# Kernel tuning notes

Hardware: AMD Instinct MI355X
Metric: run time of the kernel (lower is better)

## Reference

```python
"""One inference step (DEPTH layers) of a hybrid decoder whose token mixers run in parallel branches.

Layer: x -> RMSNorm -> ONE combined input projection whose columns are split into
  [q | k | v] for stick-breaking attention (16 heads x 64), [u] for the multi-scale
  pooling mixer (4 channel groups x 256), and [g_attn | g_pool] per-channel gate logits (D_MODEL each).
  Branch A: per-head QK-norm, stick-breaking attention (no softmax, no positions, strictly causal,
            learned per-head logit offset), heads projected to D_MODEL.
  Branch B: causal trailing-window means (windows 2,4,8,16 per group) minus the token, per-group
            linear map into D_MODEL/4 channels each (-> D_MODEL), learned per-channel scale.
  merged = sigmoid(g_attn) * A + sigmoid(g_pool) * B ; x = x + merged @ w_out
  x = x + SwiGLU(RMSNorm(x)).

Inputs:
  x_prompt   (BATCH, SEQ, D_MODEL)           positions 0..SEQ-1
  x_sample   (DEC_BATCH, DEC_SEQ, D_MODEL)   positions PAST_LEN..PAST_LEN+DEC_SEQ-1
  cache_k    (DEPTH, N_POOL_PAGES, PAGE_SIZE, N_HEADS, HEAD_DIM)  paged post-QK-norm keys
  cache_v    (DEPTH, N_POOL_PAGES, PAGE_SIZE, N_HEADS, HEAD_DIM)  paged values
  state_pool (DEPTH, DEC_BATCH, POOL_STATE, POOL_WIDTH)            last 15 pooling-input rows
  page_table (DEC_BATCH, PAST_LEN // PAGE_SIZE) int32
  weights (leading DEPTH axis).
Output tuple:
  y_prompt       (BATCH, SEQ, D_MODEL)
  y_sample       (DEC_BATCH, DEC_SEQ, D_MODEL)
  k_prompt_new   (DEPTH, BATCH, SEQ, N_HEADS, HEAD_DIM)
  v_prompt_new   (DEPTH, BATCH, SEQ, N_HEADS, HEAD_DIM)
  pool_prompt_new(DEPTH, BATCH, POOL_STATE, POOL_WIDTH)
  k_sample_new   (DEPTH, DEC_BATCH, DEC_SEQ, N_HEADS, HEAD_DIM)
  v_sample_new   (DEPTH, DEC_BATCH, DEC_SEQ, N_HEADS, HEAD_DIM)
  pool_sample_new(DEPTH, DEC_BATCH, POOL_STATE, POOL_WIDTH)
"""
import jax, jax.numpy as jnp
from jax import lax

D_MODEL = 2048
BATCH = 2
SEQ = 4096
DEPTH = 1
DEC_BATCH = 8
DEC_SEQ = 4
PAST_LEN = 16384
PAGE_SIZE = 128

N_HEADS = 16
HEAD_DIM = 64
ATTN_WIDTH = N_HEADS * HEAD_DIM
POOL_WINDOWS = (2, 4, 8, 16)
POOL_GROUPS = len(POOL_WINDOWS)
POOL_WIDTH = D_MODEL // 2
POOL_GROUP_CH = POOL_WIDTH // POOL_GROUPS
POOL_OUT_CH = D_MODEL // POOL_GROUPS
POOL_STATE = max(POOL_WINDOWS) - 1
D_FF = ((8 * D_MODEL // 3 + 255) // 256) * 256
IN_COLS = 3 * ATTN_WIDTH + POOL_WIDTH + 2 * D_MODEL
Q_BLOCK = 128
RMS_EPS = 1e-6
SB_BIAS_HI = -5.0
SB_BIAS_LO = -10.0


def rms_norm(x, g):
    xf = x.astype(jnp.float32)
    xf = xf * lax.rsqrt(jnp.mean(xf * xf, axis=-1, keepdims=True) + RMS_EPS)
    return xf.astype(x.dtype) * g


def in_proj(x, norm_g, w_in, q_g, k_g):
    b, t = x.shape[:2]
    h = rms_norm(x, norm_g) @ w_in
    cuts = [ATTN_WIDTH, 2 * ATTN_WIDTH, 3 * ATTN_WIDTH, 3 * ATTN_WIDTH + POOL_WIDTH,
            3 * ATTN_WIDTH + POOL_WIDTH + D_MODEL]
    q, k, v, u, g_attn, g_pool = jnp.split(h, cuts, axis=-1)
    q = rms_norm(q.reshape(b, t, N_HEADS, HEAD_DIM), q_g)
    k = rms_norm(k.reshape(b, t, N_HEADS, HEAD_DIM), k_g)
    v = v.reshape(b, t, N_HEADS, HEAD_DIM)
    return q, k, v, u, g_attn, g_pool


def stick_breaking(q, k, v, sb_bias, q_pos, k_pos):
    z = jnp.einsum('bthd,bshd->bhts', q.astype(jnp.float32), k.astype(jnp.float32)) * (HEAD_DIM ** -0.5)
    z = z + sb_bias.astype(jnp.float32)[None, :, None, None]
    causal = k_pos[None, :] < q_pos[:, None]
    log_keep = jnp.where(causal, jax.nn.log_sigmoid(-z), 0.0)
    after = lax.cumsum(log_keep, axis=3, reverse=True) - log_keep
    log_a = jnp.where(causal, jax.nn.log_sigmoid(z) + after, -jnp.inf)
    a = jnp.exp(log_a).astype(v.dtype)
    return jnp.einsum('bhts,bshd->bthd', a, v)


def stick_breaking_blocked(q, k, v, sb_bias):
    b, s = q.shape[:2]
    nb = s // Q_BLOCK
    pos = jnp.arange(s, dtype=jnp.int32)
    q_blocks = q.reshape(b, nb, Q_BLOCK, N_HEADS, HEAD_DIM).swapaxes(0, 1)
    p_blocks = pos.reshape(nb, Q_BLOCK)
    out = lax.map(lambda qp: stick_breaking(qp[0], k, v, sb_bias, qp[1], pos), (q_blocks, p_blocks))
    return out.swapaxes(0, 1).reshape(b, s, N_HEADS, HEAD_DIM)


def pool_branch(u_ext, pos, w_pool, pool_scale):
    b = u_ext.shape[0]
    t = pos.shape[0]
    uf = u_ext.astype(jnp.float32)
    cs = jnp.concatenate([jnp.zeros((b, 1, POOL_WIDTH), jnp.float32), jnp.cumsum(uf, axis=1)], axis=1)
    u_new = uf[:, POOL_STATE:]
    groups = []
    for g, w in enumerate(POOL_WINDOWS):
        lo, hi = g * POOL_GROUP_CH, (g + 1) * POOL_GROUP_CH
        win_sum = cs[:, POOL_STATE + 1:, lo:hi] - cs[:, POOL_STATE + 1 - w:POOL_STATE + 1 - w + t, lo:hi]
        cnt = jnp.minimum(w, pos + 1).astype(jnp.float32)[None, :, None]
        groups.append(win_sum / cnt - u_new[..., lo:hi])
    p = jnp.stack(groups, axis=2).astype(u_ext.dtype)
    out = jnp.einsum('btgc,gce->btge', p, w_pool).reshape(b, t, D_MODEL)
    return out * pool_scale


def merge_and_ffn(x, o_attn, o_pool, g_attn, g_pool, w_attn_proj, w_out, norm2_g, w_gate_up, w_down):
    b, t = x.shape[:2]
    a = o_attn.reshape(b, t, ATTN_WIDTH) @ w_attn_proj
    mixed = jax.nn.sigmoid(g_attn) * a + jax.nn.sigmoid(g_pool) * o_pool
    h = x + mixed @ w_out
    gate, up = jnp.split(rms_norm(h, norm2_g) @ w_gate_up, 2, axis=-1)
    return h + (jax.nn.silu(gate) * up) @ w_down


def setup_inputs(seed: int = 0) -> dict:
    key = jax.random.key(seed)
    ks = jax.random.split(key, 20)
    n_pages = PAST_LEN // PAGE_SIZE
    n_used = DEC_BATCH * n_pages
    n_pool = n_used + (n_used + 3) // 4
    f32 = jnp.float32

    def nrm(k, shape, scale=1.0):
        return jax.random.normal(k, shape, f32) * scale

    page_table = jax.random.permutation(ks[5], n_pool)[:n_used].reshape(DEC_BATCH, n_pages).astype(jnp.int32)
    sb_bias = jnp.broadcast_to(jnp.linspace(SB_BIAS_HI, SB_BIAS_LO, N_HEADS, dtype=f32), (DEPTH, N_HEADS)) \
        + nrm(ks[17], (DEPTH, N_HEADS), 0.1)
    return {
        "x_prompt": nrm(ks[0], (BATCH, SEQ, D_MODEL)),
        "x_sample": nrm(ks[1], (DEC_BATCH, DEC_SEQ, D_MODEL)),
        "cache_k": nrm(ks[2], (DEPTH, n_pool, PAGE_SIZE, N_HEADS, HEAD_DIM)),
        "cache_v": nrm(ks[3], (DEPTH, n_pool, PAGE_SIZE, N_HEADS, HEAD_DIM)),
        "state_pool": nrm(ks[4], (DEPTH, DEC_BATCH, POOL_STATE, POOL_WIDTH)),
        "page_table": page_table,
        "norm1_g": 1.0 + nrm(ks[6], (DEPTH, D_MODEL), 0.1),
        "w_in": nrm(ks[7], (DEPTH, D_MODEL, IN_COLS), D_MODEL ** -0.5),
        "q_norm_g": 1.0 + nrm(ks[8], (DEPTH, HEAD_DIM), 0.1),
        "k_norm_g": 1.0 + nrm(ks[9], (DEPTH, HEAD_DIM), 0.1),
        "sb_bias": sb_bias,
        "w_attn_proj": nrm(ks[10], (DEPTH, ATTN_WIDTH, D_MODEL), ATTN_WIDTH ** -0.5),
        "w_pool": nrm(ks[11], (DEPTH, POOL_GROUPS, POOL_GROUP_CH, POOL_OUT_CH), POOL_GROUP_CH ** -0.5),
        "pool_scale": 1.0 + nrm(ks[12], (DEPTH, D_MODEL), 0.1),
        "w_out": nrm(ks[13], (DEPTH, D_MODEL, D_MODEL), D_MODEL ** -0.5),
        "norm2_g": 1.0 + nrm(ks[14], (DEPTH, D_MODEL), 0.1),
        "w_gate_up": nrm(ks[15], (DEPTH, D_MODEL, 2 * D_FF), D_MODEL ** -0.5),
        "w_down": nrm(ks[16], (DEPTH, D_FF, D_MODEL), D_FF ** -0.5),
    }


def reference(x_prompt, x_sample, cache_k, cache_v, state_pool, page_table, norm1_g, w_in,
              q_norm_g, k_norm_g, sb_bias, w_attn_proj, w_pool, pool_scale, w_out, norm2_g, w_gate_up, w_down):
    b_p, seq = x_prompt.shape[:2]
    b_s, t_s = x_sample.shape[:2]
    n_pages = page_table.shape[1]
    past_len = n_pages * cache_k.shape[2]
    pos_p = jnp.arange(seq, dtype=jnp.int32)
    pos_s = past_len + jnp.arange(t_s, dtype=jnp.int32)
    k_pos_s = jnp.arange(past_len + t_s, dtype=jnp.int32)

    xp, xs = x_prompt, x_sample
    kp_l, vp_l, up_l, ks_l, vs_l, us_l = [], [], [], [], [], []
    for l in range(DEPTH):
        q, k, v, u, ga, gb = in_proj(xp, norm1_g[l], w_in[l], q_norm_g[l], k_norm_g[l])
        o_attn = stick_breaking_blocked(q, k, v, sb_bias[l])
        u_ext = jnp.concatenate([jnp.zeros((b_p, POOL_STATE, POOL_WIDTH), u.dtype), u], axis=1)
        o_pool = pool_branch(u_ext, pos_p, w_pool[l], pool_scale[l])
        kp_l.append(k)
        vp_l.append(v)
        up_l.append(u_ext[:, -POOL_STATE:])
        xp = merge_and_ffn(xp, o_attn, o_pool, ga, gb, w_attn_proj[l], w_out[l], norm2_g[l],
                           w_gate_up[l], w_down[l])

        q, k, v, u, ga, gb = in_proj(xs, norm1_g[l], w_in[l], q_norm_g[l], k_norm_g[l])
        k_past = cache_k[l][page_table].reshape(b_s, past_len, N_HEADS, HEAD_DIM)
        v_past = cache_v[l][page_table].reshape(b_s, past_len, N_HEADS, HEAD_DIM)
        k_all = jnp.concatenate([k_past, k], axis=1)
        v_all = jnp.concatenate([v_past, v], axis=1)
        o_attn = stick_breaking(q, k_all, v_all, sb_bias[l], pos_s, k_pos_s)
        u_ext = jnp.concatenate([state_pool[l], u], axis=1)
        o_pool = pool_branch(u_ext, pos_s, w_pool[l], pool_scale[l])
        ks_l.append(k)
        vs_l.append(v)
        us_l.append(u_ext[:, -POOL_STATE:])
        xs = merge_and_ffn(xs, o_attn, o_pool, ga, gb, w_attn_proj[l], w_out[l], norm2_g[l],
                           w_gate_up[l], w_down[l])

    k_prompt_new = jnp.stack(kp_l, axis=0)
    v_prompt_new = jnp.stack(vp_l, axis=0)
    pool_prompt_new = jnp.stack(up_l, axis=0)
    k_sample_new = jnp.stack(ks_l, axis=0)
    v_sample_new = jnp.stack(vs_l, axis=0)
    pool_sample_new = jnp.stack(us_l, axis=0)
    return (xp, xs, k_prompt_new, v_prompt_new, pool_prompt_new, k_sample_new, v_sample_new, pool_sample_new)
```

## Files before the change

kernel.hip:

```cpp
#include <hip/hip_runtime.h>
#include <cstdio>
#include <cstdint>

#define LAS __attribute__((address_space(3)))
#define GAS __attribute__((address_space(1)))
typedef unsigned short bf16_t;
typedef short bf16x8 __attribute__((ext_vector_type(8)));
typedef short s16x4 __attribute__((ext_vector_type(4)));
typedef float f32x2 __attribute__((ext_vector_type(2)));
typedef float f32x4 __attribute__((ext_vector_type(4)));
typedef float f32x16 __attribute__((ext_vector_type(16)));
typedef unsigned u32x2 __attribute__((ext_vector_type(2)));
typedef unsigned u32x4 __attribute__((ext_vector_type(4)));
typedef __bf16 bf16x2_t __attribute__((ext_vector_type(2)));

#ifndef MK_N_LAUNCHES
#define MK_N_LAUNCHES 1
#endif

constexpr int DM = 2048, NB = 2, SEQ = 4096, MP = NB * SEQ, DB = 8, DS = 4, MS = DB * DS, MR = MP + MS, MPAD = 8448;
constexpr int NH = 16, HD = 64, AW = 1024, PW = 1024, DFF = 5632, INC = 8192;
constexpr int PAST = 16384, PAGE = 128, NPG = PAST / PAGE, PSTATE = 15;
constexpr int DCH = 32;
constexpr float LOG2E = 1.4426950408889634f, C2 = 0.125f * LOG2E, EPS = 1e-6f;
constexpr size_t OFF_YP = 0, OFF_YS = (size_t)MP * DM, OFF_KP = OFF_YS + (size_t)MS * DM, OFF_VP = OFF_KP + (size_t)MP * AW, OFF_PP = OFF_VP + (size_t)MP * AW,
                 OFF_KS = OFF_PP + (size_t)NB * PSTATE * PW, OFF_VS = OFF_KS + (size_t)MS * AW, OFF_PS = OFF_VS + (size_t)MS * AW, OUT_TOTAL = OFF_PS + (size_t)DB * PSTATE * PW;

__device__ __forceinline__ unsigned cvtpk(float lo, float hi) { f32x2 v = {lo, hi}; bf16x2_t b = __builtin_convertvector(v, bf16x2_t); return __builtin_bit_cast(unsigned, b); }
__device__ __forceinline__ float bflo(unsigned u) { return __uint_as_float(u << 16); }
__device__ __forceinline__ float bfhi(unsigned u) { return __uint_as_float(u & 0xffff0000u); }
__device__ __forceinline__ u32x4 pack8(const f32x4 a, const f32x4 b) { u32x4 w; w.x = cvtpk(a[0], a[1]); w.y = cvtpk(a[2], a[3]); w.z = cvtpk(b[0], b[1]); w.w = cvtpk(b[2], b[3]); return w; }
__device__ __forceinline__ void unpack8(const u32x4 w, f32x4& a, f32x4& b) { a = (f32x4){bflo(w.x), bfhi(w.x), bflo(w.y), bfhi(w.y)}; b = (f32x4){bflo(w.z), bfhi(w.z), bflo(w.w), bfhi(w.w)}; }
__device__ __forceinline__ float sigm(float x) { return 1.0f / (1.0f + __expf(-x)); }

namespace pg8 {
constexpr int BM = 256, BK = 64, HALF = 128, HTB = HALF * BK * 2  , STAGE_BYTES = 8 * HTB, NXCD = 8, WGM = 8;
__host__ __device__ __forceinline__ int lds_byte(int r, int c) { const int st = (r >> 4) * 2 + (c >> 5), rr = r & 15, cc = c & 31, ob = rr * 64 + cc * 2; return st * 1024 + (ob ^ (((ob >> 9) & 1) << 5)); }
__host__ __device__ __forceinline__ void stage_rc(int b, int& R, int& C) { const int st = b / 1024, sb = b % 1024, swz = sb ^ (((sb >> 9) & 1) << 5); R = (st >> 1) * 16 + swz / 64; C = (st & 1) * 32 + (swz % 64) / 2; }
__host__ __device__ __forceinline__ int perm32(int rho) { const int n = rho >> 4, i = rho & 15; return 8 * (i >> 2) + 4 * n + (i & 3); }

struct Unit { int pm, pn; };
struct Gemm { const bf16_t* A; const bf16_t* Bt; int lda, ldb, K, agrp_shift, agrp_stride; };

struct StaticOrder {
    int nM, nN, nwg, G, c;
    __host__ __device__ void init(int M, int N, int G_, int c_) { nM = M / BM; nN = N / BM; nwg = nM * nN; G = G_; c = c_; }
    __host__ __device__ bool next(int i, Unit& u) const {
        const long L = (long)i * G + c; if (L >= nwg) return false;
        int wgid = (int)L; { const int q = nwg / NXCD, r = nwg % NXCD, xcd = wgid % NXCD, off = wgid / NXCD; wgid = (xcd < r ? xcd * (q + 1) : r * (q + 1) + (xcd - r) * q) + off; }
        const int nig = WGM * nN, gid = wgid / nig, fm = gid * WGM, gsz = (nM - fm) < WGM ? (nM - fm) : WGM;
        u.pm = fm + ((wgid % nig) % gsz); u.pn = (wgid % nig) / gsz; return true;
    }
    __device__ __forceinline__ void a_ready(const Unit&) const {}
    __device__ __forceinline__ void done(const Unit&) const {}
};

template <class Epi, class Sched>
__device__ __forceinline__ void gemm_phase(LAS unsigned char* lds, const Gemm g, const Sched& S, const Epi& E) {
    const int tid = threadIdx.x, wid = __builtin_amdgcn_readfirstlane(tid >> 6), lane = tid & 63, wr = wid >> 2, wc = wid & 3, fr = lane & 15, fq = lane >> 4;
    int nt = g.K / BK; asm volatile("" : "+s"(nt));
    unsigned voffA[2], voffB[2];
#pragma unroll
    for (int i = 0; i < 2; ++i) { int R, C; stage_rc(tid * 16 + i * 8192, R, C); const int Rb = Epi::PERM ? ((R & ~31) + perm32(R & 31)) : R;
        voffA[i] = (unsigned)(R * g.lda + C) * 2u; voffB[i] = (unsigned)(Rb * g.ldb + C) * 2u; }
    const size_t kstep = (size_t)(BK * 2);
    const size_t hstepA = (size_t)HALF * g.lda * 2, hstepB = (size_t)HALF * g.ldb * 2;
    const size_t tstepA = 2 * hstepA, tstepB = 2 * hstepB;
    const unsigned ldsw = (unsigned)wid * 1024u;
    const int aoff = lds_byte(wr * 64 + fr, fq * 8), boff = lds_byte(wc * 32 + fr, fq * 8);
#define PG8_SA(b, h) (((b) * 2 + (h)) * HTB)
#define PG8_SB(b, h) ((4 + (b) * 2 + (h)) * HTB)
#define PG8_STAGE(bufoff, gbase, voff) do { _Pragma("unroll") for (int _i = 0; _i < 2; ++_i) \
        __builtin_amdgcn_global_load_lds((const unsigned*)((const char*)(gbase) + (voff)[_i]), (LAS unsigned*)(lds + (bufoff) + ldsw + _i * 8192), 16, 0, 0); } while (0)
#define PG8_LDA(dst, b, h) do { _Pragma("unroll") for (int m = 0; m < 4; ++m) _Pragma("unroll") for (int k = 0; k < 2; ++k) dst[m][k] = *(const LAS bf16x8*)(lds + PG8_SA(b, h) + aoff + m * 2048 + k * 1024); } while (0)
#define PG8_LDB(dst, b, h) do { _Pragma("unroll") for (int n = 0; n < 2; ++n) _Pragma("unroll") for (int k = 0; k < 2; ++k) dst[n][k] = *(const LAS bf16x8*)(lds + PG8_SB(b, h) + boff + n * 2048 + k * 1024); } while (0)
#define PG8_MMA(ai, bj, At, Bt) do { __builtin_amdgcn_s_setprio(1); _Pragma("unroll") for (int m = 0; m < 4; ++m) _Pragma("unroll") for (int n = 0; n < 2; ++n) _Pragma("unroll") for (int k = 0; k < 2; ++k) \
        acc[ai][bj][m][n] = __builtin_amdgcn_mfma_f32_16x16x32_bf16(Bt[n][k], At[m][k], acc[ai][bj][m][n], 0, 0, 0); __builtin_amdgcn_s_setprio(0); } while (0)
#define PG8_WAIT_V(n) asm volatile("s_waitcnt vmcnt(" #n ")" ::: "memory")
#define PG8_WAIT_L(n) asm volatile("s_waitcnt lgkmcnt(" #n ")" ::: "memory")
#define PG8_BAR __builtin_amdgcn_s_barrier()
#define PG8_SCHED __builtin_amdgcn_sched_barrier(0)
#define PG8_ABASE(u) ((const char*)g.A + (size_t)(u).pm * tstepA + (size_t)(((u).pn >> g.agrp_shift) * g.agrp_stride) * 2)
    Unit cur, nxt; int ui = 0;
    if (!S.next(0, cur)) return;
    f32x4 acc[2][2][4][2];
#pragma unroll
    for (int a = 0; a < 2; ++a)
#pragma unroll
        for (int b = 0; b < 2; ++b)
#pragma unroll
            for (int m = 0; m < 4; ++m)
#pragma unroll
                for (int n = 0; n < 2; ++n) acc[a][b][m][n] = (f32x4){0.f, 0.f, 0.f, 0.f};
    bf16x8 At[4][2], B0[2][2], B1[2][2];
    const char* cA = PG8_ABASE(cur); const char* cB = (const char*)g.Bt + (size_t)cur.pn * tstepB;
    S.a_ready(cur);
    PG8_STAGE(PG8_SB(0, 0), cB, voffB); PG8_STAGE(PG8_SB(0, 1), cB + hstepB, voffB); PG8_STAGE(PG8_SA(0, 0), cA, voffA); PG8_STAGE(PG8_SA(0, 1), cA + hstepA, voffA);
    if (wr == 1) PG8_BAR;
    PG8_WAIT_V(2); PG8_BAR;
    PG8_STAGE(PG8_SB(1, 0), cB + kstep, voffB); PG8_STAGE(PG8_SA(1, 0), cA + kstep, voffA); PG8_STAGE(PG8_SB(1, 1), cB + hstepB + kstep, voffB);
// ... 107 lines not shown
    static constexpr bool PERM = true;
    const bf16_t* SGB; const float* ps; bf16_t* MIX;
    __device__ __forceinline__ void operator()(const f32x4 (&acc)[2][2][4][2], const Unit& u, int wr, int wc, int fr, int fq) const {
        EPI_ROWS_BEGIN
#pragma unroll
            for (int bj = 0; bj < 2; ++bj) {
                const int col = u.pn * BM + bj * HALF + wc * 32 + 8 * fq;
                f32x4 s0, s1; unpack8(*(const u32x4*)(SGB + (size_t)row * DM + col), s0, s1);
                const f32x4 p0 = *(const f32x4*)(ps + col), p1 = *(const f32x4*)(ps + col + 4);
                *(u32x4*)(MIX + (size_t)row * DM + col) = pack8(acc[ai][bj][m][0] * p0 * s0, acc[ai][bj][m][1] * p1 * s1);
            }
        EPI_ROWS_END
    }
};
struct EpiProj {
    static constexpr bool PERM = true;
    const bf16_t* SGA; bf16_t* MIX;
    __device__ __forceinline__ void operator()(const f32x4 (&acc)[2][2][4][2], const Unit& u, int wr, int wc, int fr, int fq) const {
        EPI_ROWS_BEGIN
#pragma unroll
            for (int bj = 0; bj < 2; ++bj) {
                const int col = u.pn * BM + bj * HALF + wc * 32 + 8 * fq;
                f32x4 s0, s1, q0, q1; unpack8(*(const u32x4*)(SGA + (size_t)row * DM + col), s0, s1); unpack8(*(const u32x4*)(MIX + (size_t)row * DM + col), q0, q1);
                *(u32x4*)(MIX + (size_t)row * DM + col) = pack8(acc[ai][bj][m][0] * s0 + q0, acc[ai][bj][m][1] * s1 + q1);
            }
        EPI_ROWS_END
    }
};
struct EpiOut {
    static constexpr bool PERM = true;
    const float *xp, *xs; float* H; bf16_t* HB; float* SS;
    __device__ __forceinline__ void operator()(const f32x4 (&acc)[2][2][4][2], const Unit& u, int wr, int wc, int fr, int fq) const {
        EPI_ROWS_BEGIN
            const float* xr = row0 < MP ? xp + (size_t)row * DM : xs + (size_t)(row - MP) * DM;
            float ss = 0.f;
#pragma unroll
            for (int bj = 0; bj < 2; ++bj) {
                const int col = u.pn * BM + bj * HALF + wc * 32 + 8 * fq;
                const f32x4 h0 = *(const f32x4*)(xr + col) + acc[ai][bj][m][0], h1 = *(const f32x4*)(xr + col + 4) + acc[ai][bj][m][1];
                *(f32x4*)(H + (size_t)row * DM + col) = h0; *(f32x4*)(H + (size_t)row * DM + col + 4) = h1;
                *(u32x4*)(HB + (size_t)row * DM + col) = pack8(h0, h1);
                ss += (h0[0] * h0[0] + h0[1] * h0[1]) + (h0[2] * h0[2] + h0[3] * h0[3]) + (h1[0] * h1[0] + h1[1] * h1[1]) + (h1[2] * h1[2] + h1[3] * h1[3]);
            }
            ss += __shfl_xor(ss, 16); ss += __shfl_xor(ss, 32);
            if (fq == 0) SS[(size_t)row * 32 + u.pn * 4 + wc] = ss;
        EPI_ROWS_END
    }
};
struct EpiGU {
    static constexpr bool PERM = true;
    const float* SS; bf16_t* ACT;
    __device__ __forceinline__ void operator()(const f32x4 (&acc)[2][2][4][2], const Unit& u, int wr, int wc, int fr, int fq) const {
        EPI_ROWS_BEGIN
            const f32x4* sp = (const f32x4*)(SS + (size_t)row * 32);
            f32x4 t = sp[0];
#pragma unroll
            for (int j = 1; j < 8; ++j) t += sp[j];
            const float rstd = rsqrtf(((t[0] + t[1]) + (t[2] + t[3])) * (1.0f / DM) + EPS);
            const int col = u.pn * HALF + wc * 32 + 8 * fq;
            f32x4 a0, a1;
#pragma unroll
            for (int e = 0; e < 4; ++e) { const float g0 = acc[ai][0][m][0][e] * rstd, g1 = acc[ai][0][m][1][e] * rstd;
                a0[e] = g0 * sigm(g0) * (acc[ai][1][m][0][e] * rstd); a1[e] = g1 * sigm(g1) * (acc[ai][1][m][1][e] * rstd); }
            *(u32x4*)(ACT + (size_t)row * DFF + col) = pack8(a0, a1);
        EPI_ROWS_END
    }
};
struct EpiDown {
    static constexpr bool PERM = true;
    float* H;
    __device__ __forceinline__ void operator()(const f32x4 (&acc)[2][2][4][2], const Unit& u, int wr, int wc, int fr, int fq) const {
        EPI_ROWS_BEGIN
#pragma unroll
            for (int bj = 0; bj < 2; ++bj) {
                float* hp = H + (size_t)row * DM + u.pn * BM + bj * HALF + wc * 32 + 8 * fq;
                const f32x4 y0 = *(const f32x4*)hp + acc[ai][bj][m][0], y1 = *(const f32x4*)(hp + 4) + acc[ai][bj][m][1];
                *(f32x4*)hp = y0; *(f32x4*)(hp + 4) = y1;
            }
        EPI_ROWS_END
    }
};
}

namespace att {
typedef short v4i16_t __attribute__((ext_vector_type(4)));
typedef LAS const char* lds_cptr;
constexpr int LDS_K = 0, LDS_V = 16384, LDS_OST = 32768, LDS_BYTES = 65536;
__device__ __forceinline__ s16x4 vtr(lds_cptr p) { return __builtin_bit_cast(s16x4, __builtin_amdgcn_ds_read_tr16_b64_v4i16((LAS v4i16_t*)p)); }

template <int MODE>
__device__ __forceinline__ void sb_tile(f32x16 (&o)[2], float& carry, const bf16x8 (&qr)[4], lds_cptr kp, lds_cptr vp, float bias2, int qrel, int hi) {
    f32x16 p0, p1;
#pragma unroll
    for (int r = 0; r < 16; ++r) { p0[r] = bias2; p1[r] = bias2; }
#pragma unroll
    for (int d0 = 0; d0 < 4; ++d0) {
        const bf16x8 b0 = *(const LAS bf16x8*)(kp + d0 * 2048), b1 = *(const LAS bf16x8*)(kp + d0 * 2048 + 512);
        p0 = __builtin_amdgcn_mfma_f32_32x32x16_bf16(b0, qr[d0], p0, 0, 0, 0);
        p1 = __builtin_amdgcn_mfma_f32_32x32x16_bf16(b1, qr[d0], p1, 0, 0, 0);
    }
    if (MODE == 1) {
#pragma unroll
        for (int r = 0; r < 16; ++r) { const int kv = (r & 3) + 8 * (r >> 2) + 4 * hi; if (kv >= qrel) p0[r] = -INFINITY; if (kv + 32 >= qrel) p1[r] = -INFINITY; }
    }
    float e[32], s[32], G[8];
#pragma unroll
    for (int r = 0; r < 16; ++r) { e[r] = __builtin_amdgcn_exp2f(p0[r]); e[16 + r] = __builtin_amdgcn_exp2f(p1[r]); }
#pragma unroll
    for (int r = 0; r < 32; ++r) s[r] = __builtin_amdgcn_rcpf(1.0f + e[r]);
#pragma unroll
    for (int gi = 0; gi < 8; ++gi) { s[4 * gi + 2] *= s[4 * gi + 3]; s[4 * gi + 1] *= s[4 * gi + 2]; s[4 * gi] *= s[4 * gi + 1]; G[gi] = s[4 * gi]; }
    float S = carry;
#pragma unroll
    for (int gi = 7; gi >= 0; --gi) {
        const auto rr = __builtin_amdgcn_permlane32_swap(__float_as_uint(G[gi]), __float_as_uint(G[gi]), false, false);
        const float Glo = __uint_as_float(rr[0]), Ghi = __uint_as_float(rr[1]);
        const float E = hi ? S : S * Ghi;
#pragma unroll
        for (int j = 0; j < 4; ++j) e[4 * gi + j] = e[4 * gi + j] * s[4 * gi + j] * E;
        S = S * (Glo * Ghi);
    }
    carry = S;
    bf16x8 pa[4];
#pragma unroll
    for (int ks = 0; ks < 4; ++ks) { u32x4 w; w.x = cvtpk(e[8 * ks], e[8 * ks + 1]); w.y = cvtpk(e[8 * ks + 2], e[8 * ks + 3]); w.z = cvtpk(e[8 * ks + 4], e[8 * ks + 5]); w.w = cvtpk(e[8 * ks + 6], e[8 * ks + 7]);
        pa[ks] = __builtin_bit_cast(bf16x8, w); }
#pragma unroll
    for (int dh = 0; dh < 2; ++dh)
#pragma unroll
        for (int ks = 0; ks < 4; ++ks) {
            const s16x4 lo = vtr(vp + dh * 4096 + ks * 1024), hi4 = vtr(vp + dh * 4096 + ks * 1024 + 512);
            const bf16x8 vf = (bf16x8){lo[0], lo[1], lo[2], lo[3], hi4[0], hi4[1], hi4[2], hi4[3]};
            o[dh] = __builtin_amdgcn_mfma_f32_32x32x16_bf16(pa[ks], vf, o[dh], 0, 0, 0);
        }
}

__device__ __forceinline__ void prompt_unit(int b, int h, int qb, const bf16_t* Q, const bf16_t* K, const bf16_t* V, bf16_t* O, const float* sbb, LAS unsigned char* lds) {
    const int tid = threadIdx.x, lane = tid & 63, r32 = lane & 31, hi = lane >> 5; const int wid = __builtin_amdgcn_readfirstlane(tid >> 6);
    const size_t rowbase = (size_t)b * SEQ; const int q0 = qb * 256;
    const bf16_t* Qw = Q + (rowbase + q0 + wid * 32) * AW + h * HD;
    const bf16_t* Kh = K + rowbase * AW + h * HD; const bf16_t* Vh = V + rowbase * AW + h * HD;
    const bf16_t* ksrc = Kh + (size_t)lane * AW + wid * 8;
    const bf16_t* vsrc = Vh + (size_t)(16 * (wid & 3) + (lane >> 2)) * AW + (wid >> 2) * 32 + (lane & 3) * 8;
    const lds_cptr l3 = (lds_cptr)lds;
    const lds_cptr kp0 = l3 + LDS_K + hi * 1024 + r32 * 16;
    const lds_cptr vp0 = l3 + LDS_V + ((lane >> 4) & 1) * 32 + (lane & 3) * 8 + (4 * hi + ((lane & 15) >> 2)) * 64;
#define ATT_DMA(t, slot) do { \
        __builtin_amdgcn_global_load_lds((const unsigned*)(ksrc + (size_t)(t) * 64 * AW), (LAS unsigned*)(lds + LDS_K + (slot) * 8192 + wid * 1024), 16, 0, 0); \
        __builtin_amdgcn_global_load_lds((const unsigned*)(vsrc + (size_t)(t) * 64 * AW), (LAS unsigned*)(lds + LDS_V + (slot) * 8192 + wid * 1024), 16, 0, 0); } while (0)
    const int NT = (q0 + 256) / 64;
    ATT_DMA(NT - 1, 0);
    bf16x8 qr[4];
#pragma unroll
    for (int d0 = 0; d0 < 4; ++d0) qr[d0] = *(const bf16x8*)(Qw + (size_t)r32 * AW + d0 * 16 + hi * 8);
    const float bias2 = sbb[h] * LOG2E;
    f32x16 o[2]; o[0] = f32x16{}; o[1] = f32x16{};
    float carry = 1.0f;
    asm volatile("s_waitcnt vmcnt(0)" ::: "memory"); __builtin_amdgcn_s_barrier();
    int slot = 0;
    for (int t = NT - 1; t >= 0; --t) {
        if (t > 0) ATT_DMA(t - 1, slot ^ 1);
        const int qmin = q0 + wid * 32 - 64 * t;
        if (qmin + 31 > 0) {
            if (qmin >= 64) sb_tile<0>(o, carry, qr, kp0 + slot * 8192, vp0 + slot * 8192, bias2, 0, hi);
            else sb_tile<1>(o, carry, qr, kp0 + slot * 8192, vp0 + slot * 8192, bias2, qmin + r32, hi);
        }
// ... 134 lines not shown
            xb_add(&bar[XB_XGEN(b.x)], 1u);
            asm volatile("s_waitcnt vmcnt(0)" ::: "memory");
        } else {
            XB_SPIN(xb_ld(&bar[XB_XGEN(b.x)]) == gen, bar);
            __builtin_amdgcn_fence(__ATOMIC_ACQUIRE, "agent");
            asm volatile("s_waitcnt vmcnt(0)" ::: "memory");
        }
    }
    __syncthreads();
}

__device__ __forceinline__ float wave_sum(float v) {
#pragma unroll
    for (int o = 1; o < 64; o <<= 1) v += __shfl_xor(v, o);
    return v;
}

__device__ __forceinline__ void p0_transpose_item(const float* src, int ldn, bf16_t* dst, int ldk, const float* ksc, LAS float* scr, int lane) {
#pragma unroll 8
    for (int i = 0; i < 32; ++i) { const int kk = 2 * i + (lane >> 5); float v = src[(size_t)kk * ldn + (lane & 31)]; if (ksc) v *= ksc[kk]; scr[kk * 33 + (lane & 31)] = v; }
    LDS_WAIT(); asm volatile("" ::: "memory");
    const int c = lane & 7;
#pragma unroll
    for (int j = 0; j < 4; ++j) { const int n = (lane >> 3) + 8 * j; const LAS float* s = scr + (8 * c) * 33 + n;
        u32x4 o; o.x = cvtpk(s[0 * 33], s[1 * 33]); o.y = cvtpk(s[2 * 33], s[3 * 33]); o.z = cvtpk(s[4 * 33], s[5 * 33]); o.w = cvtpk(s[6 * 33], s[7 * 33]);
        *(u32x4*)(dst + (size_t)n * ldk + 8 * c) = o; }
    LDS_WAIT(); asm volatile("" ::: "memory");
}

struct Args { const void* in[18]; float* out; unsigned char* ws; int ph_lo, ph_hi, li, pad; };

__global__ void __launch_bounds__(NWAVES * 64, 2) fwd_kernel(Args args) {
    extern __shared__ __attribute__((aligned(16))) unsigned char lds_raw[];
    LAS unsigned char* lds = (LAS unsigned char*)lds_raw;
    volatile LAS unsigned* MISC = (volatile LAS unsigned*)(lds + MISC_OFF);
    const int tid = threadIdx.x, lane = tid & 63, wave = __builtin_amdgcn_readfirstlane(tid >> 6);
    const int G = gridDim.x; const int bx = blockIdx.x; const int vcu = (G % 8 == 0) ? (bx % 8) * (G / 8) + bx / 8 : bx;
    const int gw = vcu * NWAVES + wave, NGW = G * NWAVES;
    unsigned char* ws = args.ws;
    unsigned* ctl = (unsigned*)(ws + WS_CTL);
    const float* x_p = (const float*)args.in[0]; const float* x_s = (const float*)args.in[1];
    const float* cache_k = (const float*)args.in[2]; const float* cache_v = (const float*)args.in[3];
    const float* state_pool = (const float*)args.in[4]; const int* page_table = (const int*)args.in[5];
    const float* norm1_g = (const float*)args.in[6]; const float* w_in = (const float*)args.in[7];
    const float* q_g = (const float*)args.in[8]; const float* k_g = (const float*)args.in[9]; const float* sb_bias = (const float*)args.in[10];
    const float* w_ap = (const float*)args.in[11]; const float* w_pool = (const float*)args.in[12]; const float* pool_scale = (const float*)args.in[13];
    const float* w_out = (const float*)args.in[14]; const float* norm2_g = (const float*)args.in[15]; const float* w_gu = (const float*)args.in[16]; const float* w_down = (const float*)args.in[17];
    float* out = args.out;
    bf16_t* Win_t = (bf16_t*)(ws + WS_WIN); bf16_t* Wap_t = (bf16_t*)(ws + WS_WAP); bf16_t* Wpool_t = (bf16_t*)(ws + WS_WPOOL); bf16_t* Wout_t = (bf16_t*)(ws + WS_WOUT);
    bf16_t* Wgu_t = (bf16_t*)(ws + WS_WGU); bf16_t* Wd_t = (bf16_t*)(ws + WS_WD);
    bf16_t* XN = (bf16_t*)(ws + WS_XN); bf16_t* Qb = (bf16_t*)(ws + WS_Q); bf16_t* Kb = (bf16_t*)(ws + WS_K); bf16_t* Vb = (bf16_t*)(ws + WS_V);
    float* U = (float*)(ws + WS_U); bf16_t* SGA = (bf16_t*)(ws + WS_SGA); bf16_t* SGB = (bf16_t*)(ws + WS_SGB); bf16_t* Pb = (bf16_t*)(ws + WS_P); bf16_t* Ob = (bf16_t*)(ws + WS_O);
    bf16_t* MIX = (bf16_t*)(ws + WS_MIX); bf16_t* HB = (bf16_t*)(ws + WS_HB); float* SS = (float*)(ws + WS_SS); bf16_t* ACT = (bf16_t*)(ws + WS_ACT);
    float* DPO = (float*)(ws + WS_DPO); float* DPW = (float*)(ws + WS_DPW);

    for (int u = tid; u < (LDS_BYTES - LDSCTL_OFF) / 4; u += NWAVES * 64) ((LAS unsigned*)(lds + LDSCTL_OFF))[u] = 0u;
    __syncthreads();
    XcdBarrier bar; bar.bar = ctl + CW_BAR + args.li * XCD_BAR_WORDS; bar.x = 0; bar.st = nullptr;
    if (MK_N_LAUNCHES != N_PHASES) bar = xcd_barrier_post(ctl + CW_BAR + args.li * XCD_BAR_WORDS, MISC + 8);
    const int lo = args.ph_lo, hi_ph = args.ph_hi;
#define IN(k) (lo <= (k) && (k) < hi_ph)
#define BOTH(k) (IN(k) && IN((k) + 1))
#define GRID_BAR() do { if (MK_N_LAUNCHES != N_PHASES) xcd_barrier(bar); } while (0)

    if (IN(0)) {
        LAS float* scr = (LAS float*)(lds + RING_OFF + wave * 16384);
        constexpr int I_IN = (DM / 64) * (INC / 32), I_AP = (AW / 64) * (DM / 32), I_PL = 4 * (256 / 64) * (512 / 32), I_OUT = (DM / 64) * (DM / 32), I_GU = (DM / 64) * (2 * DFF / 32), I_DN = (DFF / 64) * (DM / 32);
        constexpr int NITEMS = I_IN + I_AP + I_PL + I_OUT + I_GU + I_DN;
        for (int it = gw; it < NITEMS; it += NGW) {
            int r = it;
            if (r < I_IN) { const int nblk = INC / 32, kb = r / nblk, nb = r % nblk, P0 = 32 * nb, pn = P0 >> 8, bj = (P0 >> 7) & 1, wc = (P0 >> 5) & 3, n0 = 256 * pn + 64 * wc + 32 * bj;
                p0_transpose_item(w_in + (size_t)(64 * kb) * INC + n0, INC, Win_t + (size_t)P0 * DM + 64 * kb, DM, nullptr, scr, lane); continue; } r -= I_IN;
            if (r < I_AP) { const int nblk = DM / 32, kb = r / nblk, nb = r % nblk;
                p0_transpose_item(w_ap + (size_t)(64 * kb) * DM + 32 * nb, DM, Wap_t + (size_t)(32 * nb) * AW + 64 * kb, AW, nullptr, scr, lane); continue; } r -= I_AP;
            if (r < I_PL) { const int gp = r / 64, r2 = r % 64, kb = r2 / 16, nb = r2 % 16;
                p0_transpose_item(w_pool + (size_t)gp * 256 * 512 + (size_t)(64 * kb) * 512 + 32 * nb, 512, Wpool_t + (size_t)(512 * gp + 32 * nb) * 256 + 64 * kb, 256, nullptr, scr, lane); continue; } r -= I_PL;
            if (r < I_OUT) { const int nblk = DM / 32, kb = r / nblk, nb = r % nblk;
                p0_transpose_item(w_out + (size_t)(64 * kb) * DM + 32 * nb, DM, Wout_t + (size_t)(32 * nb) * DM + 64 * kb, DM, nullptr, scr, lane); continue; } r -= I_OUT;
            if (r < I_GU) { const int nblk = 2 * DFF / 32, kb = r / nblk, nb = r % nblk, P0 = 32 * nb, pn = P0 >> 8, bj = (P0 >> 7) & 1, i0 = P0 & 127, n0 = bj * DFF + 128 * pn + i0;
                p0_transpose_item(w_gu + (size_t)(64 * kb) * (2 * DFF) + n0, 2 * DFF, Wgu_t + (size_t)P0 * DM + 64 * kb, DM, norm2_g + 64 * kb, scr, lane); continue; } r -= I_GU;
            { const int nblk = DM / 32, kb = r / nblk, nb = r % nblk;
                p0_transpose_item(w_down + (size_t)(64 * kb) * DM + 32 * nb, DM, Wd_t + (size_t)(32 * nb) * DFF + 64 * kb, DFF, nullptr, scr, lane); }
        }
        for (int mrow = gw; mrow < MPAD; mrow += NGW) {
            unsigned long long* o8 = (unsigned long long*)(XN + (size_t)mrow * DM) + lane;
            if (mrow < MR) {
                const float* xrow = mrow < MP ? x_p + (size_t)mrow * DM : x_s + (size_t)(mrow - MP) * DM;
                const f32x4* xr = (const f32x4*)xrow + lane;
                f32x4 v[8]; float s = 0.f;
#pragma unroll
                for (int j = 0; j < 8; ++j) { v[j] = xr[64 * j]; s += (v[j][0] * v[j][0] + v[j][1] * v[j][1]) + (v[j][2] * v[j][2] + v[j][3] * v[j][3]); }
                const float rstd = rsqrtf(wave_sum(s) * (1.0f / DM) + EPS);
#pragma unroll
                for (int j = 0; j < 8; ++j) { const f32x4 gg = *((const f32x4*)norm1_g + lane + 64 * j); const f32x4 y = v[j] * rstd * gg;
                    o8[64 * j] = (unsigned long long)cvtpk(y[0], y[1]) | ((unsigned long long)cvtpk(y[2], y[3]) << 32); }
            } else {
#pragma unroll
                for (int j = 0; j < 8; ++j) o8[64 * j] = 0ull;
            }
        }
        if (BOTH(0)) GRID_BAR();
    }

    if (IN(1)) {
        pg8::Gemm g{XN, Win_t, DM, DM, DM, 0, 0}; pg8::StaticOrder S; S.init(MPAD, INC, G, bx);
        pg8::EpiIn E{Qb, Kb, Vb, SGA, SGB, U, out, q_g, k_g};
        pg8::gemm_phase<pg8::EpiIn, pg8::StaticOrder>(lds + RING_OFF, g, S, E);
        if (BOTH(1)) GRID_BAR();
    }

    if (IN(2)) {
        for (int it = gw; it < (MP / 32) * 4; it += NGW) {
            const int rb = it >> 2, gp = it & 3, w = 2 << gp, row0 = rb * 32, pos0 = row0 & (SEQ - 1), c = 256 * gp + 4 * lane;
            const float* up = U + (size_t)row0 * PW + c;
            f32x4 s = (f32x4){0.f, 0.f, 0.f, 0.f};
            for (int j = 1; j < w; ++j) if (pos0 - j >= 0) s += *(const f32x4*)(up - (long)j * PW);
            for (int i = 0; i < 32; ++i) {
                const int pos = pos0 + i;
                const f32x4 ut = *(const f32x4*)(up + (size_t)i * PW);
                s += ut;
                const float cnt = (float)(pos + 1 < w ? pos + 1 : w);
                const f32x4 p = s / cnt - ut;
                *(u32x2*)(Pb + (size_t)(row0 + i) * PW + c) = (u32x2){cvtpk(p[0], p[1]), cvtpk(p[2], p[3])};
                if (pos - (w - 1) >= 0) s -= *(const f32x4*)(up + (long)(i - (w - 1)) * PW);
                if (pos >= SEQ - PSTATE) *(f32x4*)(out + OFF_PP + ((size_t)(row0 / SEQ) * PSTATE + (pos - (SEQ - PSTATE))) * PW + c) = ut;
            }
        }
        for (int it = gw; it < DB * 4; it += NGW) {
            const int b = it >> 2, gp = it & 3, w = 2 << gp, c = 256 * gp + 4 * lane;
            const float* st = state_pool + (size_t)b * PSTATE * PW + c; const float* un = U + (size_t)(MP + b * DS) * PW + c;
            for (int i = 0; i < DS; ++i) {
                f32x4 s = (f32x4){0.f, 0.f, 0.f, 0.f};
                for (int j = 0; j < w; ++j) { const int e = PSTATE + i - j; s += e >= PSTATE ? *(const f32x4*)(un + (size_t)(e - PSTATE) * PW) : *(const f32x4*)(st + (size_t)e * PW); }
                const f32x4 ut = *(const f32x4*)(un + (size_t)i * PW);
                const f32x4 p = s / (float)w - ut;
                *(u32x2*)(Pb + (size_t)(MP + b * DS + i) * PW + c) = (u32x2){cvtpk(p[0], p[1]), cvtpk(p[2], p[3])};
            }
            for (int j = 0; j < PSTATE; ++j) { const int e = DS + j;
                *(f32x4*)(out + OFF_PS + ((size_t)b * PSTATE + j) * PW + c) = e >= PSTATE ? *(const f32x4*)(un + (size_t)(e - PSTATE) * PW) : *(const f32x4*)(st + (size_t)e * PW); }
        }
        __syncthreads();
        for (int half = 0; half < 2; ++half) {
            if ((half == 0) == ((vcu & 1) == 0)) {
                for (int id = vcu; id < DB * DCH; id += G) att::decode_unit(id / DCH, id % DCH, Qb, cache_k, cache_v, page_table, sb_bias, DPO, DPW, lds + RING_OFF);
            } else {
                for (int pi = vcu; pi < NB * NH * 8; pi += G) { const int bh = pi >> 3, s = pi & 7;
                    att::prompt_unit(bh / NH, bh % NH, s, Qb, Kb, Vb, Ob, sb_bias, lds + RING_OFF);
                    att::prompt_unit(bh / NH, bh % NH, 15 - s, Qb, Kb, Vb, Ob, sb_bias, lds + RING_OFF); }
            }
            __syncthreads();
        }
        if (BOTH(2)) GRID_BAR();
    }

    if (IN(3)) {
        for (int id = gw; id < DB * NH * DS; id += NGW) {
            const int b = id / (NH * DS), h = (id / DS) % NH, i = id % DS;
            const size_t r0 = (size_t)(MP + b * DS);
            const float qd = bflo((unsigned)Qb[(r0 + i) * AW + h * HD + lane]);
            const float bias2 = sb_bias[h] * LOG2E;
            float carry = 1.0f, o = 0.f;
            for (int j = i - 1; j >= 0; --j) {
                const float kd = bflo((unsigned)Kb[(r0 + j) * AW + h * HD + lane]), vd = bflo((unsigned)Vb[(r0 + j) * AW + h * HD + lane]);
                const float z2 = wave_sum(qd * kd) + bias2;
                const float e = __builtin_amdgcn_exp2f(z2), w = __builtin_amdgcn_rcpf(1.0f + e);
                carry *= w; o += e * carry * vd;
            }
            const float* op = DPO + (((size_t)b * NH + h) * DCH * DS + i) * HD + lane; const float* wp = DPW + ((size_t)b * NH + h) * DCH * DS + i;
            for (int c = DCH - 1; c >= 0; --c) { o += carry * op[(size_t)c * DS * HD]; carry *= wp[c * DS]; }
            Ob[(r0 + i) * AW + h * HD + lane] = (bf16_t)(cvtpk(o, 0.f) & 0xffffu);
        }
        if (BOTH(3)) GRID_BAR();
    }

    if (IN(4)) {
        pg8::StaticOrder S; S.init(MPAD, DM, G, bx);
        { pg8::Gemm g{Pb, Wpool_t, PW, 256, 256, 1, 256}; pg8::EpiPool E{SGB, pool_scale, MIX};
          pg8::gemm_phase<pg8::EpiPool, pg8::StaticOrder>(lds + RING_OFF, g, S, E); }
        { pg8::Gemm g{Ob, Wap_t, AW, AW, AW, 0, 0}; pg8::EpiProj E{SGA, MIX};
          pg8::gemm_phase<pg8::EpiProj, pg8::StaticOrder>(lds + RING_OFF, g, S, E); }
        if (BOTH(4)) GRID_BAR();
    }

    if (IN(5)) {
        pg8::Gemm g{MIX, Wout_t, DM, DM, DM, 0, 0}; pg8::StaticOrder S; S.init(MPAD, DM, G, bx);
        pg8::EpiOut E{x_p, x_s, out, HB, SS};
        pg8::gemm_phase<pg8::EpiOut, pg8::StaticOrder>(lds + RING_OFF, g, S, E);
        if (BOTH(5)) GRID_BAR();
    }

    if (IN(6)) {
        pg8::Gemm g{HB, Wgu_t, DM, DM, DM, 0, 0}; pg8::StaticOrder S; S.init(MPAD, 2 * DFF, G, bx);
        pg8::EpiGU E{SS, ACT};
        pg8::gemm_phase<pg8::EpiGU, pg8::StaticOrder>(lds + RING_OFF, g, S, E);
        if (BOTH(6)) GRID_BAR();
    }

    if (IN(7)) {
        pg8::Gemm g{ACT, Wd_t, DFF, DFF, DFF, 0, 0}; pg8::StaticOrder S; S.init(MPAD, DM, G, bx);
        pg8::EpiDown E{out};
        pg8::gemm_phase<pg8::EpiDown, pg8::StaticOrder>(lds + RING_OFF, g, S, E);
    }
#undef IN
#undef BOTH
#undef GRID_BAR
}

extern "C" void kernel_launch(void* const* d_in, const int* in_sizes, int n_in, void* d_out, int out_size, void* d_ws, size_t ws_size, hipStream_t stream) {
    static int grid = 0;
    if (grid == 0) {
        if (n_in != 18 || (size_t)out_size != OUT_TOTAL || ws_size < WS_END) { fprintf(stderr, "kernel_launch: unexpected sizes (n_in %d, out %d, ws %zu)\n", n_in, out_size, ws_size); grid = -1; return; }
        int dev = 0, cus = 0, per_cu = 0;
        if (hipGetDevice(&dev) != hipSuccess || hipDeviceGetAttribute(&cus, hipDeviceAttributeMultiprocessorCount, dev) != hipSuccess) { grid = -1; return; }
        if (hipFuncSetAttribute((const void*)fwd_kernel, hipFuncAttributeMaxDynamicSharedMemorySize, LDS_BYTES) != hipSuccess) { fprintf(stderr, "kernel_launch: hipFuncSetAttribute failed\n"); grid = -1; return; }
        if (hipOccupancyMaxActiveBlocksPerMultiprocessor(&per_cu, (const void*)fwd_kernel, NWAVES * 64, LDS_BYTES) != hipSuccess || per_cu < 1)
            fprintf(stderr, "kernel_launch: occupancy query reports %d workgroups per CU\n", per_cu);
        (void)hipGetLastError();
        grid = cus;
    }
    if (grid < 0) return;
    if (hipMemsetAsync((char*)d_ws + WS_CTL, 0, CTL_ZERO_BYTES, stream) != hipSuccess) return;
    Args a{};
    for (int i = 0; i < 18; ++i) a.in[i] = d_in[i];
    a.out = (float*)d_out; a.ws = (unsigned char*)d_ws;
    if (MK_N_LAUNCHES == N_PHASES) {
        for (int li = 0; li < N_PHASES; ++li) { a.ph_lo = li; a.ph_hi = li + 1; a.li = 0; hipLaunchKernelGGL(fwd_kernel, dim3(grid), dim3(NWAVES * 64), LDS_BYTES, stream, a); }
    } else {
        a.ph_lo = 0; a.ph_hi = N_PHASES; a.li = 0;
        hipLaunchKernelGGL(fwd_kernel, dim3(grid), dim3(NWAVES * 64), LDS_BYTES, stream, a);
    }
}
```

Before: 1.637 ms.

## Handle decode rows with split-K skinny GEMM units instead of padded tiles

The main tiled GEMM phases now cover only the prompt rows (MP) instead of the padded MPAD range. The 32 decode rows are handled by a new split-K path: 8 waves each take a K slice, reduce their partials through LDS, and apply per-phase epilogues for the in-proj, pool/proj, out, gate-up and down GEMMs. This removes wasted padded-tile work and puts the skinny decode GEMMs on the blocks that finish last, at the cost of extra LDS reductions and syncs. A PROBE_PH launch-splitting debug option is also added but is off by default.

```diff
diff --git a/kernel.hip b/kernel.hip
--- a/kernel.hip
+++ b/kernel.hip
@@ -16,6 +16,9 @@
 
 #ifndef MK_N_LAUNCHES
 #define MK_N_LAUNCHES 1
+#endif
+#ifndef PROBE_PH
+#define PROBE_PH -1
 #endif
 
 constexpr int DM = 2048, NB = 2, SEQ = 4096, MP = NB * SEQ, DB = 8, DS = 4, MS = DB * DS, MR = MP + MS, MPAD = 8448;
@@ -289,6 +292,115 @@
 };
 }
 
+
+namespace sk {
+constexpr int PSTR = 68, PART_FLOATS = 32 * PSTR, RED_OFF = 8 * PART_FLOATS * 4;
+template <class Epi>
+__device__ __forceinline__ void unit(LAS unsigned char* lds, const bf16_t* A, int lda, const bf16_t* B0, const bf16_t* B1, int ldb, int K, const Epi& E, int j) {
+    const int tid = threadIdx.x, lane = tid & 63, r32 = lane & 31, hi = lane >> 5; const int wid = __builtin_amdgcn_readfirstlane(tid >> 6);
+    const int kc = K >> 3;
+    const bf16_t* ap = A + (size_t)r32 * lda + wid * kc + hi * 8;
+    const bf16_t* b0 = B0 + (size_t)r32 * ldb + wid * kc + hi * 8;
+    const bf16_t* b1 = B1 + (size_t)r32 * ldb + wid * kc + hi * 8;
+    f32x16 acc0 = f32x16{}, acc1 = f32x16{};
+#pragma unroll 4
+    for (int k = 0; k < kc; k += 16) {
+        const bf16x8 af = *(const bf16x8*)(ap + k), f0 = *(const bf16x8*)(b0 + k), f1 = *(const bf16x8*)(b1 + k);
+        acc0 = __builtin_amdgcn_mfma_f32_32x32x16_bf16(f0, af, acc0, 0, 0, 0);
+        acc1 = __builtin_amdgcn_mfma_f32_32x32x16_bf16(f1, af, acc1, 0, 0, 0);
+    }
+    LAS float* part = (LAS float*)lds + wid * PART_FLOATS + r32 * PSTR + 4 * hi;
+#pragma unroll
+    for (int g = 0; g < 4; ++g) {
+        *(LAS f32x4*)(part + 8 * g) = (f32x4){acc0[4 * g], acc0[4 * g + 1], acc0[4 * g + 2], acc0[4 * g + 3]};
+        *(LAS f32x4*)(part + 32 + 8 * g) = (f32x4){acc1[4 * g], acc1[4 * g + 1], acc1[4 * g + 2], acc1[4 * g + 3]};
+    }
+    __syncthreads();
+    { const int m = tid >> 4, c4 = (tid & 15) * 4; const LAS float* pp = (const LAS float*)lds + m * PSTR + c4;
+      f32x4 t = *(const LAS f32x4*)pp;
+#pragma unroll
+      for (int w = 1; w < 8; ++w) t += *(const LAS f32x4*)(pp + w * PART_FLOATS);
+      *(LAS f32x4*)((LAS float*)(lds + RED_OFF) + m * PSTR + c4) = t; }
+    __syncthreads();
+    E.run((const LAS float*)(lds + RED_OFF), j, tid);
+}
+__device__ __forceinline__ float sum16(float v) { v += __shfl_xor(v, 1); v += __shfl_xor(v, 2); v += __shfl_xor(v, 4); v += __shfl_xor(v, 8); return v; }
+__device__ __forceinline__ u32x2 pack4(const f32x4 a) { return (u32x2){cvtpk(a[0], a[1]), cvtpk(a[2], a[3])}; }
+__device__ __forceinline__ f32x4 unpack4(const u32x2 w) { return (f32x4){bflo(w.x), bfhi(w.x), bflo(w.y), bfhi(w.y)}; }
+struct SkIn {
+    bf16_t *Q, *Kb, *Vb, *SGA, *SGB; float* U; float* out; const float *qg, *kg;
+    __device__ __forceinline__ void run(const LAS float* red, int j, int tid) const {
+        const int m = tid >> 4, c4 = (tid & 15) * 4, kind = j >> 4; const size_t row = MP + m;
+        f32x4 v = *(const LAS f32x4*)(red + m * PSTR + c4);
+        if (kind <= 1) {
+            const float ss = sum16((v[0] * v[0] + v[1] * v[1]) + (v[2] * v[2] + v[3] * v[3]));
+            const float sc = rsqrtf(ss * (1.0f / 64.0f) + EPS) * (kind == 0 ? C2 : 1.0f);
+            const f32x4 g = *(const f32x4*)((kind == 0 ? qg : kg) + c4);
+            v = v * sc * g;
+            const int col = (j & 15) * 64 + c4;
+            if (kind == 0) *(u32x2*)(Q + row * AW + col) = pack4(v);
+            else { *(f32x4*)(out + OFF_KS + (size_t)m * AW + col) = v; *(u32x2*)(Kb + row * AW + col) = pack4(v); }
+        } else if (kind == 2) { const int col = (j - 32) * 64 + c4; *(f32x4*)(out + OFF_VS + (size_t)m * AW + col) = v; *(u32x2*)(Vb + row * AW + col) = pack4(v); }
+        else if (kind == 3) { *(f32x4*)(U + row * PW + (j - 48) * 64 + c4) = v; }
+        else { bf16_t* S = kind < 6 ? SGA : SGB; const int col = (kind < 6 ? j - 64 : j - 96) * 64 + c4;
+#pragma unroll
+            for (int e = 0; e < 4; ++e) v[e] = sigm(v[e]);
+            *(u32x2*)(S + row * DM + col) = pack4(v); }
+    }
+};
+struct SkPool {
+    const bf16_t* SGB; const float* ps; bf16_t* MIX;
+    __device__ __forceinline__ void run(const LAS float* red, int j, int tid) const {
+        const int m = tid >> 4, c4 = (tid & 15) * 4, col = j * 64 + c4; const size_t row = MP + m;
+        const f32x4 v = *(const LAS f32x4*)(red + m * PSTR + c4);
+        *(u32x2*)(MIX + row * DM + col) = pack4(v * *(const f32x4*)(ps + col) * unpack4(*(const u32x2*)(SGB + row * DM + col)));
+    }
+};
+struct SkProj {
+    const bf16_t* SGA; bf16_t* MIX;
+    __device__ __forceinline__ void run(const LAS float* red, int j, int tid) const {
+        const int m = tid >> 4, c4 = (tid & 15) * 4, col = j * 64 + c4; const size_t row = MP + m;
+        const f32x4 v = *(const LAS f32x4*)(red + m * PSTR + c4);
+        *(u32x2*)(MIX + row * DM + col) = pack4(v * unpack4(*(const u32x2*)(SGA + row * DM + col)) + unpack4(*(const u32x2*)(MIX + row * DM + col)));
+    }
+};
+struct SkOut {
+    const float* xs; float* H; bf16_t* HB; float* SS;
+    __device__ __forceinline__ void run(const LAS float* red, int j, int tid) const {
+        const int m = tid >> 4, c4 = (tid & 15) * 4, col = j * 64 + c4; const size_t row = MP + m;
+        const f32x4 h = *(const LAS f32x4*)(red + m * PSTR + c4) + *(const f32x4*)(xs + (size_t)m * DM + col);
+        *(f32x4*)(H + row * DM + col) = h; *(u32x2*)(HB + row * DM + col) = pack4(h);
+        const float ss = sum16((h[0] * h[0] + h[1] * h[1]) + (h[2] * h[2] + h[3] * h[3]));
+        if ((tid & 15) == 0) SS[row * 32 + j] = ss;
+    }
+};
+struct SkGU {
+    const float* SS; bf16_t* ACT;
+    __device__ __forceinline__ void run(const LAS float* red, int j, int tid) const {
+        if (tid < 256) {
+            const int m = tid >> 3, i4 = (tid & 7) * 4; const size_t row = MP + m;
+            const f32x4* sp = (const f32x4*)(SS + row * 32);
+            f32x4 t = sp[0];
+#pragma unroll
+            for (int q = 1; q < 8; ++q) t += sp[q];
+            const float rstd = rsqrtf(((t[0] + t[1]) + (t[2] + t[3])) * (1.0f / DM) + EPS);
+            const f32x4 g = *(const LAS f32x4*)(red + m * PSTR + i4) * rstd, up = *(const LAS f32x4*)(red + m * PSTR + 32 + i4) * rstd;
+            f32x4 a;
+#pragma unroll
+            for (int e = 0; e < 4; ++e) a[e] = g[e] * sigm(g[e]) * up[e];
+            *(u32x2*)(ACT + row * DFF + j * 32 + i4) = pack4(a);
+        }
+    }
+};
+struct SkDown {
+    float* H;
+    __device__ __forceinline__ void run(const LAS float* red, int j, int tid) const {
+        const int m = tid >> 4, c4 = (tid & 15) * 4; float* hp = H + (size_t)(MP + m) * DM + j * 64 + c4;
+        *(f32x4*)hp = *(const f32x4*)hp + *(const LAS f32x4*)(red + m * PSTR + c4);
+    }
+};
+}
+
 namespace att {
 typedef short v4i16_t __attribute__((ext_vector_type(4)));
 typedef LAS const char* lds_cptr;
@@ -589,7 +701,7 @@
             { const int nblk = DM / 32, kb = r / nblk, nb = r % nblk;
                 p0_transpose_item(w_down + (size_t)(64 * kb) * DM + 32 * nb, DM, Wd_t + (size_t)(32 * nb) * DFF + 64 * kb, DFF, nullptr, scr, lane); }
         }
-        for (int mrow = gw; mrow < MPAD; mrow += NGW) {
+        for (int mrow = gw; mrow < MR; mrow += NGW) {
             unsigned long long* o8 = (unsigned long long*)(XN + (size_t)mrow * DM) + lane;
             if (mrow < MR) {
                 const float* xrow = mrow < MP ? x_p + (size_t)mrow * DM : x_s + (size_t)(mrow - MP) * DM;
@@ -610,9 +722,12 @@
     }
 
     if (IN(1)) {
-        pg8::Gemm g{XN, Win_t, DM, DM, DM, 0, 0}; pg8::StaticOrder S; S.init(MPAD, INC, G, bx);
+        pg8::Gemm g{XN, Win_t, DM, DM, DM, 0, 0}; pg8::StaticOrder S; S.init(MP, INC, G, bx);
         pg8::EpiIn E{Qb, Kb, Vb, SGA, SGB, U, out, q_g, k_g};
         pg8::gemm_phase<pg8::EpiIn, pg8::StaticOrder>(lds + RING_OFF, g, S, E);
+        { sk::SkIn SE{Qb, Kb, Vb, SGA, SGB, U, out, q_g, k_g};
+          for (int j = G - 1 - bx; j < INC / 64; j += G) { const bf16_t* Bp = Win_t + (size_t)(256 * (j >> 2) + 32 * (j & 3)) * DM;
+              sk::unit(lds + RING_OFF, XN + (size_t)MP * DM, DM, Bp, Bp + (size_t)128 * DM, DM, DM, SE, j); } }
         if (BOTH(1)) GRID_BAR();
     }
 
@@ -681,32 +796,47 @@
     }
 
     if (IN(4)) {
-        pg8::StaticOrder S; S.init(MPAD, DM, G, bx);
+        pg8::StaticOrder S; S.init(MP, DM, G, bx);
         { pg8::Gemm g{Pb, Wpool_t, PW, 256, 256, 1, 256}; pg8::EpiPool E{SGB, pool_scale, MIX};
           pg8::gemm_phase<pg8::EpiPool, pg8::StaticOrder>(lds + RING_OFF, g, S, E); }
         { pg8::Gemm g{Ob, Wap_t, AW, AW, AW, 0, 0}; pg8::EpiProj E{SGA, MIX};
           pg8::gemm_phase<pg8::EpiProj, pg8::StaticOrder>(lds + RING_OFF, g, S, E); }
+        { sk::SkPool SE1{SGB, pool_scale, MIX}; sk::SkProj SE2{SGA, MIX};
+          for (int j = G - 1 - bx; j < DM / 64; j += G) {
+              { const bf16_t* Bp = Wpool_t + (size_t)(64 * j) * 256; sk::unit(lds + RING_OFF, Pb + (size_t)MP * PW + (j >> 3) * 256, PW, Bp, Bp + (size_t)32 * 256, 256, 256, SE1, j); }
+              __syncthreads();
+              { const bf16_t* Bp = Wap_t + (size_t)(64 * j) * AW; sk::unit(lds + RING_OFF, Ob + (size_t)MP * AW, AW, Bp, Bp + (size_t)32 * AW, AW, AW, SE2, j); }
+              __syncthreads(); } }
         if (BOTH(4)) GRID_BAR();
     }
 
     if (IN(5)) {
-        pg8::Gemm g{MIX, Wout_t, DM, DM, DM, 0, 0}; pg8::StaticOrder S; S.init(MPAD, DM, G, bx);
+        pg8::Gemm g{MIX, Wout_t, DM, DM, DM, 0, 0}; pg8::StaticOrder S; S.init(MP, DM, G, bx);
         pg8::EpiOut E{x_p, x_s, out, HB, SS};
         pg8::gemm_phase<pg8::EpiOut, pg8::StaticOrder>(lds + RING_OFF, g, S, E);
+        { sk::SkOut SE{x_s, out, HB, SS};
+          for (int j = G - 1 - bx; j < DM / 64; j += G) { const bf16_t* Bp = Wout_t + (size_t)(64 * j) * DM;
+              sk::unit(lds + RING_OFF, MIX + (size_t)MP * DM, DM, Bp, Bp + (size_t)32 * DM, DM, DM, SE, j); __syncthreads(); } }
         if (BOTH(5)) GRID_BAR();
     }
 
     if (IN(6)) {
-        pg8::Gemm g{HB, Wgu_t, DM, DM, DM, 0, 0}; pg8::StaticOrder S; S.init(MPAD, 2 * DFF, G, bx);
+        pg8::Gemm g{HB, Wgu_t, DM, DM, DM, 0, 0}; pg8::StaticOrder S; S.init(MP, 2 * DFF, G, bx);
         pg8::EpiGU E{SS, ACT};
         pg8::gemm_phase<pg8::EpiGU, pg8::StaticOrder>(lds + RING_OFF, g, S, E);
+        { sk::SkGU SE{SS, ACT};
+          for (int j = G - 1 - bx; j < DFF / 32; j += G) { const bf16_t* Bp = Wgu_t + (size_t)(256 * (j >> 2) + 32 * (j & 3)) * DM;
+              sk::unit(lds + RING_OFF, HB + (size_t)MP * DM, DM, Bp, Bp + (size_t)128 * DM, DM, DM, SE, j); __syncthreads(); } }
         if (BOTH(6)) GRID_BAR();
     }
 
     if (IN(7)) {
-        pg8::Gemm g{ACT, Wd_t, DFF, DFF, DFF, 0, 0}; pg8::StaticOrder S; S.init(MPAD, DM, G, bx);
+        pg8::Gemm g{ACT, Wd_t, DFF, DFF, DFF, 0, 0}; pg8::StaticOrder S; S.init(MP, DM, G, bx);
         pg8::EpiDown E{out};
         pg8::gemm_phase<pg8::EpiDown, pg8::StaticOrder>(lds + RING_OFF, g, S, E);
+        { sk::SkDown SE{out};
+          for (int j = G - 1 - bx; j < DM / 64; j += G) { const bf16_t* Bp = Wd_t + (size_t)(64 * j) * DFF;
+              sk::unit(lds + RING_OFF, ACT + (size_t)MP * DFF, DFF, Bp, Bp + (size_t)32 * DFF, DFF, DFF, SE, j); __syncthreads(); } }
     }
 #undef IN
 #undef BOTH
@@ -730,7 +860,10 @@
     Args a{};
     for (int i = 0; i < 18; ++i) a.in[i] = d_in[i];
     a.out = (float*)d_out; a.ws = (unsigned char*)d_ws;
-    if (MK_N_LAUNCHES == N_PHASES) {
+    if (PROBE_PH >= 0) {
+        a.ph_lo = 0; a.ph_hi = PROBE_PH + 1; a.li = 0; hipLaunchKernelGGL(fwd_kernel, dim3(grid), dim3(NWAVES * 64), LDS_BYTES, stream, a);
+        a.ph_lo = PROBE_PH; a.ph_hi = N_PHASES; a.li = 1; hipLaunchKernelGGL(fwd_kernel, dim3(grid), dim3(NWAVES * 64), LDS_BYTES, stream, a);
+    } else if (MK_N_LAUNCHES == N_PHASES) {
         for (int li = 0; li < N_PHASES; ++li) { a.ph_lo = li; a.ph_hi = li + 1; a.li = 0; hipLaunchKernelGGL(fwd_kernel, dim3(grid), dim3(NWAVES * 64), LDS_BYTES, stream, a); }
     } else {
         a.ph_lo = 0; a.ph_hi = N_PHASES; a.li = 0;
```

New measurement: 1.504 ms. -8.1%, faster.
